# Performance work log

Measured on AMD Instinct MI355X. Metric: run time of the kernel, lower is better.

The kernel has to match this reference:

```python
import jax, jax.numpy as jnp
from jax import lax

D_MODEL = 2048
BATCH = 16
SEQ = 2048
DEPTH = 4
DEC_BATCH = 32
DEC_SEQ = 64
PAST_LEN = 2048

CHUNK = 64
N_A_LAYERS = DEPTH // 2
N_B_LAYERS = DEPTH - N_A_LAYERS
D_RNN = D_MODEL
RG_BLOCKS = 8
RG_BLOCK_W = D_RNN // RG_BLOCKS
CONV_W = 4
RG_C = 8.0
N_HEADS = 16
HEAD_DIM = D_MODEL // N_HEADS
LEFT_CHUNKS = 8
LEFT = LEFT_CHUNKS * CHUNK
BAND = LEFT + CHUNK
REL_CLIP = 128
D_FF = ((8 * D_MODEL // 3 + 255) // 256) * 256
EPS = 1e-6


def _rms_norm(x, g):
    xf = x.astype(jnp.float32)
    y = xf * lax.rsqrt(jnp.mean(xf * xf, axis=-1, keepdims=True) + EPS)
    return (y * g.astype(jnp.float32)).astype(x.dtype)


def _modulate(x, shift, scale):
    return x * (1 + scale[:, None, :]) + shift[:, None, :]


def _causal_conv(x, prev, w, b):
    if prev is None:
        prev = jnp.zeros((x.shape[0], CONV_W - 1, x.shape[2]), x.dtype)
    xp = jnp.concatenate([prev.astype(x.dtype), x], axis=1)
    S = x.shape[1]
    y = b + xp[:, 0:S] * w[0]
    for k in range(1, CONV_W):
        y = y + xp[:, k:k + S] * w[k]
    return y, xp[:, -(CONV_W - 1):]


def _lru_combine(left, right):
    a1, b1 = left
    a2, b2 = right
    return a1 * a2, a2 * b1 + b2


def _rg_lru(x, h0, w_a, b_a, w_i, b_i, lam, pos0):
    B, S, C = x.shape
    xb = x.reshape(B, S, RG_BLOCKS, RG_BLOCK_W)
    r = jax.nn.sigmoid(jnp.einsum('bsni,nij->bsnj', xb, w_a).reshape(B, S, C) + b_a)
    i = jax.nn.sigmoid(jnp.einsum('bsni,nij->bsnj', xb, w_i).reshape(B, S, C) + b_i)
    log_a = -RG_C * r.astype(jnp.float32) * jax.nn.softplus(-lam.astype(jnp.float32))
    a = jnp.exp(log_a)
    mult = jnp.sqrt(-jnp.expm1(2.0 * log_a))
    pos = pos0 + jnp.arange(S)
    mult = jnp.where((pos == 0)[None, :, None], 1.0, mult)
    u = mult * (i * x).astype(jnp.float32)
    a_cum, h = lax.associative_scan(_lru_combine, (a, u), axis=1)
    if h0 is not None:
        h = h + a_cum * h0.astype(jnp.float32)[:, None, :]
    return h.astype(x.dtype), h[:, -1]


def _recurrent_block(xn, conv_prev, h0, p, a, pos0):
    gate = jax.nn.gelu(xn @ p['rg_w_gate'][a])
    xb = xn @ p['rg_w_in'][a]
    xc, conv_new = _causal_conv(xb, conv_prev, p['rg_conv_w'][a], p['rg_conv_b'][a])
    h, h_last = _rg_lru(xc, h0, p['rg_w_a'][a], p['rg_b_a'][a], p['rg_w_i'][a], p['rg_b_i'][a],
                        p['rg_lambda'][a], pos0)
    return (h * gate) @ p['rg_w_out'][a], conv_new, h_last


def _band_attention(q, k_new, v_new, k_past, v_past, rel_table):
    B, S, H, Dh = q.shape
    n_chunks = -(-S // CHUNK)
    s_pad = n_chunks * CHUNK
    if k_past is not None:
        k_past = k_past[:, -LEFT:]
        v_past = v_past[:, -LEFT:]
    n_past = 0 if k_past is None else k_past.shape[1]

    def assemble(new, past):
        parts = [jnp.zeros((B, LEFT - n_past, H, Dh), new.dtype)]
        if past is not None:
            parts.append(past.astype(new.dtype))
        parts += [new, jnp.zeros((B, s_pad - S, H, Dh), new.dtype)]
        return jnp.concatenate(parts, axis=1)

    k_full = assemble(k_new, k_past)
    v_full = assemble(v_new, v_past)
    rows = jnp.arange(LEFT + s_pad)
    valid = (rows >= LEFT - n_past) & (rows < LEFT + S)
    q_blocks = jnp.pad(q, ((0, 0), (0, s_pad - S), (0, 0), (0, 0)))
    q_blocks = q_blocks.reshape(B, n_chunks, CHUNK, H, Dh).transpose(1, 0, 2, 3, 4)
    qi = jnp.arange(CHUNK)[:, None]
    kj = jnp.arange(BAND)[None, :]
    rel_idx = jnp.clip(LEFT + qi - kj, -REL_CLIP, REL_CLIP) + REL_CLIP
    bias = rel_table[rel_idx].astype(jnp.float32).transpose(2, 0, 1)
    scale = HEAD_DIM ** -0.5

    def one_chunk(args):
        qb, c = args
        start = c * CHUNK
        kb = lax.dynamic_slice_in_dim(k_full, start, BAND, axis=1)
        vb = lax.dynamic_slice_in_dim(v_full, start, BAND, axis=1)
        vmask = lax.dynamic_slice_in_dim(valid, start, BAND, axis=0)
        s = jnp.einsum('bqhd,bkhd->bhqk', qb, kb).astype(jnp.float32) * scale + bias
        s = jnp.where(vmask, s, -1e30)
        pr = jax.nn.softmax(s, axis=-1).astype(vb.dtype)
        return jnp.einsum('bhqk,bkhd->bqhd', pr, vb)

    out = lax.map(one_chunk, (q_blocks, jnp.arange(n_chunks)))
    return out.transpose(1, 0, 2, 3, 4).reshape(B, s_pad, H, Dh)[:, :S]


def _trunk(x, c, pos0, conv_state, rnn_state, k_cache, v_cache, p):
    B, S, _ = x.shape
    cs = jax.nn.silu(c)
    conv_out, rnn_out = [], []
    k_new = None
    v_new = None
    for layer in range(DEPTH):
        mod = cs @ p['ada_w'][layer] + p['ada_b'][layer]
        sh1, sc1, g1, sh2, sc2, g2 = jnp.split(mod, 6, axis=-1)
        if layer == N_A_LAYERS:
            kvn = _rms_norm(x, p['g_kv'])
            k_new = (kvn @ p['w_k']).reshape(B, S, N_HEADS, HEAD_DIM)
            v_new = (kvn @ p['w_v']).reshape(B, S, N_HEADS, HEAD_DIM)
        hn = _modulate(_rms_norm(x, p['g_mix'][layer]), sh1, sc1)
        if layer < N_A_LAYERS:
            cp = None if conv_state is None else conv_state[layer]
            h0 = None if rnn_state is None else rnn_state[layer]
            out, cst, hst = _recurrent_block(hn, cp, h0, p, layer, pos0)
            conv_out.append(cst)
            rnn_out.append(hst)
        else:
            bl = layer - N_A_LAYERS
            q = (hn @ p['w_q'][bl]).reshape(B, S, N_HEADS, HEAD_DIM)
            o = _band_attention(q, k_new, v_new, k_cache, v_cache, p['rel_bias'][bl])
            out = o.reshape(B, S, N_HEADS * HEAD_DIM) @ p['w_o'][bl]
        x = x + g1[:, None, :] * out
        hf = _modulate(_rms_norm(x, p['g_ffn'][layer]), sh2, sc2)
        ff = (jax.nn.silu(hf @ p['ffn_w1'][layer]) * (hf @ p['ffn_w3'][layer])) @ p['ffn_w2'][layer]
        x = x + g2[:, None, :] * ff
    y = _rms_norm(x, p['g_final'])
    return y, jnp.stack(conv_out), jnp.stack(rnn_out), k_new, v_new


def setup_inputs(seed: int = 0) -> dict:
    key = jax.random.key(seed)
    ks = iter(jax.random.split(key, 40))
    f32 = jnp.float32

    def nrm(shape, scale):
        return jax.random.normal(next(ks), shape, f32) * scale

    D = D_MODEL
    HHD = N_HEADS * HEAD_DIM
    l_cache = min(LEFT, PAST_LEN)
    u = jax.random.uniform(next(ks), (N_A_LAYERS, D_RNN), f32, 0.9, 0.999)
    a0 = u ** (1.0 / RG_C)
    rg_lambda = jnp.log(a0) - jnp.log1p(-a0)
    return {
        'x_prompt': nrm((BATCH, SEQ, D), 1.0),
        'x_sample': nrm((DEC_BATCH, DEC_SEQ, D), 1.0),
        'c_prompt': nrm((BATCH, D), 1.0),
        'c_sample': nrm((DEC_BATCH, D), 1.0),
        'state_conv': nrm((N_A_LAYERS, DEC_BATCH, CONV_W - 1, D_RNN), 1.0),
        'state_rnn': nrm((N_A_LAYERS, DEC_BATCH, D_RNN), 0.5),
        'cache_k': nrm((DEC_BATCH, l_cache, N_HEADS, HEAD_DIM), 1.0),
        'cache_v': nrm((DEC_BATCH, l_cache, N_HEADS, HEAD_DIM), 1.0),
        'ada_w': nrm((DEPTH, D, 6 * D), D ** -0.5),
        'ada_b': nrm((DEPTH, 6 * D), 0.02),
        'g_mix': 1.0 + nrm((DEPTH, D), 0.02),
        'g_ffn': 1.0 + nrm((DEPTH, D), 0.02),
        'rg_w_in': nrm((N_A_LAYERS, D, D_RNN), D ** -0.5),
        'rg_w_gate': nrm((N_A_LAYERS, D, D_RNN), D ** -0.5),
        'rg_conv_w': nrm((N_A_LAYERS, CONV_W, D_RNN), CONV_W ** -0.5),
        'rg_conv_b': nrm((N_A_LAYERS, D_RNN), 0.02),
        'rg_w_a': nrm((N_A_LAYERS, RG_BLOCKS, RG_BLOCK_W, RG_BLOCK_W), RG_BLOCK_W ** -0.5),
        'rg_b_a': nrm((N_A_LAYERS, D_RNN), 0.02),
        'rg_w_i': nrm((N_A_LAYERS, RG_BLOCKS, RG_BLOCK_W, RG_BLOCK_W), RG_BLOCK_W ** -0.5),
        'rg_b_i': nrm((N_A_LAYERS, D_RNN), 0.02),
        'rg_lambda': rg_lambda,
        'rg_w_out': nrm((N_A_LAYERS, D_RNN, D), D_RNN ** -0.5),
        'g_kv': 1.0 + nrm((D,), 0.02),
        'w_k': nrm((D, HHD), D ** -0.5),
        'w_v': nrm((D, HHD), D ** -0.5),
        'w_q': nrm((N_B_LAYERS, D, HHD), D ** -0.5),
        'w_o': nrm((N_B_LAYERS, HHD, D), HHD ** -0.5),
        'rel_bias': nrm((N_B_LAYERS, 2 * REL_CLIP + 1, N_HEADS), 0.5),
        'ffn_w1': nrm((DEPTH, D, D_FF), D ** -0.5),
        'ffn_w3': nrm((DEPTH, D, D_FF), D ** -0.5),
        'ffn_w2': nrm((DEPTH, D_FF, D), D_FF ** -0.5),
        'g_final': 1.0 + nrm((D,), 0.02),
    }


def reference(x_prompt, x_sample, c_prompt, c_sample, state_conv, state_rnn, cache_k, cache_v,
              ada_w, ada_b, g_mix, g_ffn, rg_w_in, rg_w_gate, rg_conv_w, rg_conv_b, rg_w_a, rg_b_a,
              rg_w_i, rg_b_i, rg_lambda, rg_w_out, g_kv, w_k, w_v, w_q, w_o, rel_bias,
              ffn_w1, ffn_w3, ffn_w2, g_final):
    p = {
        'ada_w': ada_w, 'ada_b': ada_b, 'g_mix': g_mix, 'g_ffn': g_ffn,
        'rg_w_in': rg_w_in, 'rg_w_gate': rg_w_gate, 'rg_conv_w': rg_conv_w, 'rg_conv_b': rg_conv_b,
        'rg_w_a': rg_w_a, 'rg_b_a': rg_b_a, 'rg_w_i': rg_w_i, 'rg_b_i': rg_b_i,
        'rg_lambda': rg_lambda, 'rg_w_out': rg_w_out, 'g_kv': g_kv, 'w_k': w_k, 'w_v': w_v,
        'w_q': w_q, 'w_o': w_o, 'rel_bias': rel_bias,
        'ffn_w1': ffn_w1, 'ffn_w3': ffn_w3, 'ffn_w2': ffn_w2, 'g_final': g_final,
    }
    y_prompt, conv_prompt, rnn_prompt, k_p, v_p = _trunk(x_prompt, c_prompt, 0, None, None, None, None, p)
    keep = min(LEFT, x_prompt.shape[1])
    k_prompt = k_p[:, -keep:]
    v_prompt = v_p[:, -keep:]
    y_sample, conv_sample, rnn_sample, k_sample, v_sample = _trunk(
        x_sample, c_sample, PAST_LEN, state_conv, state_rnn, cache_k, cache_v, p)
    return (y_prompt, y_sample, conv_prompt, rnn_prompt, k_prompt, v_prompt,
            conv_sample, rnn_sample, k_sample, v_sample)
```

## Files before the change

### kernel.hip

```cpp
#include <hip/hip_runtime.h>
#include <cstdio>
#include <cstdint>

typedef unsigned short bf16_t;
typedef short bf16x8 __attribute__((ext_vector_type(8)));
typedef float f32x4 __attribute__((ext_vector_type(4)));
typedef float f32x2 __attribute__((ext_vector_type(2)));
typedef unsigned u32x2 __attribute__((ext_vector_type(2)));
typedef unsigned u32x4 __attribute__((ext_vector_type(4)));
#define LAS __attribute__((address_space(3)))

constexpr int D = 2048, DFF = 5632, NH = 16, HD = 128;
constexpr int PB = 16, PS = 2048, SB = 32, SS = 64;
constexpr int TP = PB * PS;
constexpr int TS = SB * SS;
constexpr int T = TP + TS;
constexpr int NBB = PB + SB;
constexpr int MODW = 6 * D;
constexpr int LEFT = 512, BAND = 576, RELC = 128;
constexpr float EPS = 1e-6f;

constexpr size_t O_Y = 0;
constexpr int XPITCH = 2 * 2048;
constexpr size_t O_CONVP = (size_t)T * D;
// ... 657 lines not shown
            for (int i = 0; i < 5; ++i) { const int p = t2 + 512 * i; if (p < 67 * 32) px[i] = *reinterpret_cast<const bf16x8*>(xb + (mc + 61 + (p >> 5)) * D + cbase + 8 * (p & 31)); }
#pragma unroll
            for (int i = 0; i < 2; ++i) { const int p = t2 + 512 * i; pg[i] = *reinterpret_cast<const bf16x8*>(gin + (mc + 64 + (p >> 4)) * D + gcol + 8 * (p & 15)); } }
        f32x4 acc[4][2];
#pragma unroll
        for (int m = 0; m < 4; ++m) { acc[m][0] = (f32x4){0.f, 0.f, 0.f, 0.f}; acc[m][1] = (f32x4){0.f, 0.f, 0.f, 0.f}; }
#pragma unroll
        for (int ks = 0; ks < 8; ++ks) { bf16x8 af[4];
#pragma unroll
            for (int m = 0; m < 4; ++m) af[m] = *reinterpret_cast<const bf16x8*>(XC + (16 * m + fr) * XP + 32 * ks + 8 * fq);
#pragma unroll
            for (int m = 0; m < 4; ++m) { acc[m][0] = __builtin_amdgcn_mfma_f32_16x16x32_bf16(af[m], Bf[0][ks], acc[m][0], 0, 0, 0); acc[m][1] = __builtin_amdgcn_mfma_f32_16x16x32_bf16(af[m], Bf[1][ks], acc[m][1], 0, 0, 0); } }
#pragma unroll
        for (int m = 0; m < 4; ++m)
#pragma unroll
            for (int rgi = 0; rgi < 4; ++rgi) { const int tok = 16 * m + 4 * fq + rgi;
                const float xcv = bf2f(XC[tok * XP + chl]);
                const float r = __builtin_amdgcn_rcpf(1.f + __expf(-(acc[m][0][rgi] + ba))), ig = __builtin_amdgcn_rcpf(1.f + __expf(-(acc[m][1][rgi] + bi)));
                const float av = __builtin_amdgcn_exp2f(r * c8l); const float x2 = r * c2;
                float mult = __builtin_amdgcn_sqrtf(small_x ? neg_expm1_series(x2) : neg_expm1(x2)); if (pos0 && c == 0 && tok == 0) mult = 1.f;
                acc[m][0][rgi] = av; acc[m][1][rgi] = mult * ig * xcv; }
#pragma unroll
        for (int m = 0; m < 4; ++m) {
            float A = 1.f, B = 0.f;
#pragma unroll
            for (int rgi = 0; rgi < 4; ++rgi) { B = acc[m][0][rgi] * B + acc[m][1][rgi]; A *= acc[m][0][rgi]; }
            { const float Ap = bperm(A, a16), Bp = bperm(B, a16); if (fq >= 1) { B = A * Bp + B; A = A * Ap; } }
            { const float Ap = bperm(A, a32), Bp = bperm(B, a32); if (fq >= 2) { B = A * Bp + B; A = A * Ap; } }
            float Ae = bperm(A, a16), Be = bperm(B, a16); if (fq == 0) { Ae = 1.f; Be = 0.f; }
            const float At = bperm(A, a48), Bt = bperm(B, a48);
            float h = Ae * H + Be; H = At * H + Bt;
#pragma unroll
            for (int rgi = 0; rgi < 4; ++rgi) { h = acc[m][0][rgi] * h + acc[m][1][rgi]; acc[m][1][rgi] = h; } }
#pragma unroll
        for (int m = 0; m < 4; ++m)
#pragma unroll
            for (int rgi = 0; rgi < 4; ++rgi) { bf16_t* gp = GT + (16 * m + 4 * fq + rgi) * GP + 16 * wid + fr; *gp = (bf16_t)f2bf(acc[m][1][rgi] * bf2f(*gp)); }
        if (!more && fq == 0) rnn_out[ch] = H;
        __syncthreads();
#pragma unroll
        for (int i = 0; i < 2; ++i) { const int p = tid + 512 * i, row = p >> 4, pc = p & 15; *(u32x4*)(hgo + (mc + row) * D + gcol + 8 * pc) = *(const u32x4*)(GT + row * GP + 8 * pc); }
        __syncthreads();
        if (more) {
#pragma unroll
            for (int i = 0; i < 5; ++i) { const int p = t2 + 512 * i; if (p < 67 * 32) *reinterpret_cast<bf16x8*>(XB + (p >> 5) * XP + 8 * (p & 31)) = px[i]; }
#pragma unroll
            for (int i = 0; i < 2; ++i) { const int p = t2 + 512 * i; *reinterpret_cast<bf16x8*>(GT + (p >> 4) * GP + 8 * (p & 15)) = pg[i]; }
            __syncthreads(); }
    }
    __syncthreads();
}

__device__ __forceinline__ void rglru_phase(char* lds, const bf16_t* xb, const bf16_t* gin, bf16_t* hgo, const bf16_t* wai, const float* cw, const float* cb, const float* b_a, const float* b_i, const float* lam,
                                            const float* sconv, const float* srnn, float* rnnp, float* rnns, int vcu, int G, int tid) {
    for (int uu = vcu; uu < (PB + SB) * 16; uu += G) { const bool samp = uu >= PB * 16; const int u = samp ? uu - PB * 16 : uu; const int b = u >> 4, n = (u >> 1) & 7, hf = u & 1;
        rg_unit(lds, xb, gin, hgo, wai + (size_t)n * 512 * 256, cw, cb, b_a, b_i, lam, samp ? sconv + (size_t)b * 3 * D : nullptr, samp ? srnn + (size_t)b * D : nullptr, (samp ? rnns : rnnp) + (size_t)b * D,
                samp ? (size_t)TP + (size_t)b * SS : (size_t)b * PS, samp ? 1 : PS / 64, n * 256, hf, !samp, tid); }
}
}

constexpr int NWAVES = 8;
constexpr int RING_BYTES = 139264;
constexpr int MISC_OFF = RING_BYTES + 320;
constexpr int LDS_BYTES = 159744;
static_assert(EPI_LDS_OFF >= MISC_OFF + 256 && EPI_LDS_OFF + 2 * EPI_LDS_HALF <= LDS_BYTES, "epilogue prefetch area inside the LDS allocation");
using pg8::bf16_t;

__device__ __forceinline__ float lane_xor_f(float v, int lane4) { return __int_as_float(__builtin_amdgcn_ds_bpermute(lane4, __float_as_int(v))); }
__device__ __forceinline__ float wave_sum(float v, int lane) {
#pragma unroll
    for (int o = 1; o < 64; o <<= 1) v += lane_xor_f(v, (lane ^ o) << 2);
    return v;
}
__device__ __forceinline__ float wave_max(float v, int lane) {
#pragma unroll
    for (int o = 1; o < 64; o <<= 1) v = fmaxf(v, lane_xor_f(v, (lane ^ o) << 2));
    return v;
}

struct Args { const float* in[32]; float* out; unsigned char* ws; };
typedef const __attribute__((address_space(4))) unsigned char* kaptr_t;
__device__ __forceinline__ kaptr_t ka_fresh() { kaptr_t ka = (kaptr_t)__builtin_amdgcn_kernarg_segment_ptr(); asm volatile("" : "+s"(ka)); return ka; }
__device__ __forceinline__ const float* arg_in(kaptr_t ka, int i) { return *(const float* const __attribute__((address_space(4)))*)(ka + 8 * i); }
__device__ __forceinline__ float* arg_out(kaptr_t ka) { return *(float* const __attribute__((address_space(4)))*)(ka + 8 * 32); }
__device__ __forceinline__ unsigned char* arg_ws(kaptr_t ka) { return *(unsigned char* const __attribute__((address_space(4)))*)(ka + 8 * 33); }
#define GAS __attribute__((address_space(1)))
struct TItem { const GAS float* W; GAS bf16_t* WT; const GAS float* kscale  ; int K, N, mode, off, item; };
__device__ __forceinline__ void t_load(const TItem& t, float (&v)[32], int lane) {
    const int nblk = t.N / 32, kb = t.item / nblk, nb = t.item % nblk; const GAS float* p = t.W + (size_t)(64 * kb + (lane >> 5)) * t.N + 32 * nb + (lane & 31);
#pragma unroll
    for (int i = 0; i < 32; ++i) v[i] = p[(size_t)(2 * i) * t.N];
    if (t.kscale) { const GAS float* ks = t.kscale + 64 * kb + (lane >> 5);
#pragma unroll
        for (int i = 0; i < 32; ++i) v[i] *= ks[2 * i]; }
}
__device__ __forceinline__ void t_finish(const TItem& t, const float (&v)[32], LAS float* scr, int lane) {
    const int nblk = t.N / 32, kb = t.item / nblk, nb = t.item % nblk, k0 = 64 * kb, n0 = 32 * nb;
#pragma unroll
    for (int i = 0; i < 32; ++i) scr[(2 * i + (lane >> 5)) * 33 + (lane & 31)] = v[i];
    LDS_WAIT(); asm volatile("" ::: "memory");
    const int c = lane & 7;
#pragma unroll
    for (int j = 0; j < 4; ++j) { const int n = (lane >> 3) + 8 * j; const LAS float* s = scr + (8 * c) * 33 + n;
        u32x4 o; o.x = pk2(s[0 * 33], s[1 * 33]); o.y = pk2(s[2 * 33], s[3 * 33]); o.z = pk2(s[4 * 33], s[5 * 33]); o.w = pk2(s[6 * 33], s[7 * 33]);
        const int nc = n0 + n; const int drow = t.mode == 0 ? t.off + nc : (t.mode == 1 ? ((nc >> 7) * 256 + (nc & 127) + t.off) : (2 * nc + t.off));
        *(GAS u32x4*)(t.WT + (size_t)drow * t.K + k0 + 8 * c) = o; }
}
constexpr int T_IB = 2048;
constexpr int T_I13 = 32 * (DFF / 32);
constexpr int T_I2 = (DFF / 64) * 64;
constexpr int T_S0 = 6 * T_IB, T_S1 = T_S0 + 4 * T_IB, T_S2 = T_S1 + 2 * T_IB, T_S3 = T_S2 + 32 * 32, T_S4 = T_S3 + 8 * T_I13, T_S5 = T_S4 + 4 * T_I2;
__device__ __forceinline__ TItem t_decode(kaptr_t ka, int it) {
    unsigned char* ws = arg_ws(ka); TItem t; t.kscale = nullptr;
    if (it < T_S0) { const int mi = it / T_IB, l = mi / 3, ty = mi % 3;
        t.W = (const GAS float*)((ty == 0 ? arg_in(ka, 13) : (ty == 1 ? arg_in(ka, 12) : arg_in(ka, 21))) + (size_t)l * D * D); t.WT = (GAS bf16_t*)(ty == 2 ? (bf16_t*)(ws + WS_WRGO) + (size_t)l * D * D : (bf16_t*)(ws + WS_WGI) + (size_t)l * 2 * D * D);
        t.K = D; t.N = D; t.mode = 0; t.off = ty == 1 ? D : 0; t.item = it % T_IB; }
    else if (it < T_S1) { const int q = it - T_S0, mi = q / T_IB, l = mi >> 1, ty = mi & 1;
        t.W = (const GAS float*)((ty == 0 ? arg_in(ka, 25) : arg_in(ka, 26)) + (size_t)l * D * D); t.WT = (GAS bf16_t*)((bf16_t*)(ws + (ty == 0 ? WS_WQ : WS_WO)) + (size_t)l * D * D); t.K = D; t.N = D; t.mode = 0; t.off = 0; t.item = q % T_IB; }
    else if (it < T_S2) { const int q = it - T_S1, ty = q / T_IB;
        t.W = (const GAS float*)(ty == 0 ? arg_in(ka, 23) : arg_in(ka, 24)); t.WT = (GAS bf16_t*)((bf16_t*)(ws + WS_WKV)); t.kscale = (const GAS float*)arg_in(ka, 22);     t.K = D; t.N = D; t.mode = 0; t.off = ty == 0 ? 0 : D; t.item = q % T_IB; }
    else if (it < T_S3) { const int q = it - T_S2, mi = q / 32, ln = mi >> 1, ty = mi & 1;
        t.W = (const GAS float*)((ty == 0 ? arg_in(ka, 16) : arg_in(ka, 18)) + (size_t)ln * 256 * 256); t.WT = (GAS bf16_t*)((bf16_t*)(ws + WS_WAI) + (size_t)ln * 512 * 256); t.K = 256; t.N = 256; t.mode = 2; t.off = ty; t.item = q % 32; }
    else if (it < T_S4) { const int q = it - T_S3, mi = q / T_I13, l = mi >> 1, ty = mi & 1;
        t.W = (const GAS float*)((ty == 0 ? arg_in(ka, 28) : arg_in(ka, 29)) + (size_t)l * D * DFF); t.WT = (GAS bf16_t*)((bf16_t*)(ws + WS_W13) + (size_t)l * 2 * DFF * D); t.K = D; t.N = DFF; t.mode = 1; t.off = ty * 128; t.item = q % T_I13; }
    else { const int q = it - T_S4, l = q / T_I2;
        t.W = (const GAS float*)(arg_in(ka, 30) + (size_t)l * DFF * D); t.WT = (GAS bf16_t*)((bf16_t*)(ws + WS_W2) + (size_t)l * D * DFF); t.K = DFF; t.N = D; t.mode = 0; t.off = 0; t.item = q % T_I2; }
    return t;
}
__device__ __forceinline__ void p0_weights(kaptr_t ka, LAS unsigned char* lds, int gw, int NGW, int wave, int lane) {
    LAS float* scr0 = (LAS float*)(lds + wave * 16896); LAS float* scr1 = scr0 + 64 * 33;
    for (int it = 2 * gw; it < T_S5; it += 2 * NGW) {
        const TItem t0 = t_decode(ka, it), t1 = t_decode(ka, it + 1);
        float v0[32], v1[32];
        t_load(t0, v0, lane); t_load(t1, v1, lane);
        t_finish(t0, v0, scr0, lane); t_finish(t1, v1, scr1, lane);
        LDS_WAIT(); asm volatile("" ::: "memory");
    }
}

__device__ __forceinline__ void p0_cache(const float* __restrict__ ck, const float* __restrict__ cv, bf16_t* __restrict__ KS, bf16_t* __restrict__ VS, int gw, int NGW, int lane) {
    constexpr int STEPS = SB * LEFT * D / 512;
    for (int it0 = 4 * gw; it0 < 2 * STEPS; it0 += 4 * NGW) {
        f32x4 x0[4], x1[4];
#pragma unroll
        for (int u = 0; u < 4; ++u) { const int it = it0 + u; const bool isv = it >= STEPS; const size_t e = (size_t)(isv ? it - STEPS : it) * 512 + lane * 8; const float* src = (isv ? cv : ck) + e; x0[u] = *(const f32x4*)src; x1[u] = *(const f32x4*)(src + 4); }
#pragma unroll
        for (int u = 0; u < 4; ++u) { const int it = it0 + u; const bool isv = it >= STEPS; const size_t e = (size_t)(isv ? it - STEPS : it) * 512 + lane * 8;
            const size_t bj = e >> 11, col = e & (D - 1), b = bj >> 9, j = bj & (LEFT - 1);
            u32x4 w; w.x = pk2(x0[u][0], x0[u][1]); w.y = pk2(x0[u][2], x0[u][3]); w.z = pk2(x1[u][0], x1[u][1]); w.w = pk2(x1[u][2], x1[u][3]);
            *(u32x4*)((isv ? VS : KS) + (b * BAND + j) * D + col) = w; }
    }
}

__device__ __forceinline__ void p0_mod(const float* __restrict__ c_p, const float* __restrict__ c_s, const float* __restrict__ ada_w, const float* __restrict__ ada_b, float* __restrict__ mod, LAS unsigned char* lds, int vcu, int G, int tid) {
    LAS float* cs = (LAS float*)lds;
    LAS float* red = (LAS float*)lds;
    const int cp = tid & 31, ks = tid >> 5, lane = tid & 63, wv = tid >> 6;
    for (int item = vcu; item < 4 * 192; item += G) {
        const int l = item / 192, j0 = (item % 192) * 64;
        f32x2 acc[NBB];
#pragma unroll
        for (int bb = 0; bb < NBB; ++bb) acc[bb] = (f32x2){0.f, 0.f};
        for (int kc = 0; kc < 8; ++kc) {
            __syncthreads();
#pragma unroll 4
            for (int i = 0; i < 24; ++i) { const int idx = tid + 512 * i, bb = idx >> 8, kk = idx & 255; const float c = bb < PB ? c_p[bb * D + kc * 256 + kk] : c_s[(bb - PB) * D + kc * 256 + kk]; cs[kk * NBB + bb] = c / (1.0f + __expf(-c)); }
            __syncthreads();
            f32x2 w2[16];
            const float* wp = ada_w + ((size_t)l * D + kc * 256 + ks * 16) * MODW + j0 + 2 * cp;
#pragma unroll
            for (int i = 0; i < 16; ++i) w2[i] = *(const f32x2*)(wp + (size_t)i * MODW);
#pragma unroll
            for (int i = 0; i < 16; ++i) { const LAS f32x4* cr = (const LAS f32x4*)(cs + (ks * 16 + i) * NBB);
#pragma unroll
                for (int q = 0; q < 12; ++q) { const f32x4 c4 = cr[q];
#pragma unroll
                    for (int e = 0; e < 4; ++e) acc[4 * q + e] += w2[i] * c4[e]; } }
        }
#pragma unroll
        for (int bb = 0; bb < NBB; ++bb) {
            { auto r = __builtin_amdgcn_permlane32_swap(__float_as_uint(acc[bb][0]), __float_as_uint(acc[bb][0]), false, false); acc[bb][0] = __uint_as_float(r[0]) + __uint_as_float(r[1]); }
            { auto r = __builtin_amdgcn_permlane32_swap(__float_as_uint(acc[bb][1]), __float_as_uint(acc[bb][1]), false, false); acc[bb][1] = __uint_as_float(r[0]) + __uint_as_float(r[1]); } }
        __syncthreads();
        if (lane < 32) {
#pragma unroll
            for (int bb = 0; bb < NBB; ++bb) { red[(wv * 96 + 2 * bb) * 32 + lane] = acc[bb][0]; red[(wv * 96 + 2 * bb + 1) * 32 + lane] = acc[bb][1]; } }
        __syncthreads();
#pragma unroll
        for (int i = 0; i < 6; ++i) { const int o = tid + 512 * i, bb = o >> 6, col = o & 63, v = 2 * bb + (col & 1), c2 = col >> 1; float s = ada_b[l * MODW + j0 + col];
#pragma unroll
            for (int w = 0; w < 8; ++w) s += red[(w * 96 + v) * 32 + c2];
            mod[((size_t)l * NBB + bb) * MODW + j0 + col] = s; }
    }
    __syncthreads();
}

__device__ __forceinline__ void gm_tables(const float* __restrict__ g_mix, const float* __restrict__ g_ffn, const float* __restrict__ mod, float* __restrict__ gm, int gtid, int nthreads) {
    for (int e = gtid; e < 8 * NBB * (D / 4); e += nthreads) { const int k4 = e % (D / 4), b = (e / (D / 4)) % NBB, i = e / ((D / 4) * NBB), l = i >> 1;
        const f32x4 g = *(const f32x4*)((i & 1 ? g_ffn : g_mix) + (size_t)l * D + 4 * k4), sc = *(const f32x4*)(mod + ((size_t)l * NBB + b) * MODW + (i & 1 ? 4 * D : D) + 4 * k4);
        *(f32x4*)(gm + ((size_t)i * NBB + b) * D + 4 * k4) = g * (sc + 1.0f); }
}
__device__ __forceinline__ void norm0_pass(const float* __restrict__ xp_, const float* __restrict__ xs_, bf16_t* __restrict__ X, bf16_t* __restrict__ xg, const float* __restrict__ g, const float* __restrict__ mod0, pg8::ssq_t* __restrict__ ssq0, int gw, int NGW, int lane) {
    for (int m0 = gw; m0 < T; m0 += 2 * NGW) {
        const int m1 = m0 + NGW; const bool two = m1 < T; const int mb = two ? m1 : m0;
        const f32x4* xr0 = (const f32x4*)(m0 < TP ? xp_ + (size_t)m0 * D : xs_ + (size_t)(m0 - TP) * D) + lane;
        const f32x4* xr1 = (const f32x4*)(mb < TP ? xp_ + (size_t)mb * D : xs_ + (size_t)(mb - TP) * D) + lane;
        f32x4 v0[8], v1[8];
#pragma unroll
        for (int j = 0; j < 8; ++j) { v0[j] = xr0[64 * j]; v1[j] = xr1[64 * j]; }
#pragma unroll
        for (int r = 0; r < 2; ++r) { if (r == 1 && !two) break; const int m = r ? m1 : m0; const f32x4* v = r ? v1 : v0; float ss = 0.f;
#pragma unroll
            for (int j = 0; j < 8; ++j) ss += (v[j][0] * v[j][0] + v[j][1] * v[j][1]) + (v[j][2] * v[j][2] + v[j][3] * v[j][3]);
            ss = wave_sum(ss, lane); if (lane == 0) ssq0[m] = pg8::ssq_fix(ss);
            const int bb = row_bb(m); const f32x4* gp = (const f32x4*)g + lane; const f32x4* sc = (const f32x4*)(mod0 + (size_t)bb * MODW + D) + lane;
            u32x2* xc = (u32x2*)(X + (size_t)m * XPITCH) + lane; u32x2* o = (u32x2*)(xg + (size_t)m * D) + lane;
#pragma unroll
            for (int j = 0; j < 8; ++j) { { u32x2 w; w.x = pk2(v[j][0], v[j][1]); w.y = pk2(v[j][2], v[j][3]); xc[64 * j] = w; } const f32x4 z = v[j] * (gp[64 * j] * (sc[64 * j] + 1.0f)); u32x2 w; w.x = pk2(z[0], z[1]); w.y = pk2(z[2], z[3]); o[64 * j] = w; } }
    }
}
__device__ __forceinline__ void shw_tile(const float* __restrict__ sh, const bf16_t* __restrict__ Wt, float* __restrict__ dst, int N, int n0, int lane) {
    const int fr = lane & 15, fq = lane >> 4;
    f32x4 acc[3][4];
#pragma unroll
    for (int m = 0; m < 3; ++m)
#pragma unroll
        for (int j = 0; j < 4; ++j) acc[m][j] = (f32x4){0.f, 0.f, 0.f, 0.f};
    const float* ap = sh + (size_t)fr * MODW + 8 * fq; const bf16_t* bp = Wt + (size_t)(n0 + fr) * D + 8 * fq;
#pragma unroll 4
    for (int k0 = 0; k0 < D; k0 += 32) { bf16x8 af[3], bfr[4];
#pragma unroll
        for (int m = 0; m < 3; ++m) { const f32x4 x0 = *(const f32x4*)(ap + (size_t)(16 * m) * MODW + k0), x1 = *(const f32x4*)(ap + (size_t)(16 * m) * MODW + k0 + 4); u32x4 w; w.x = pk2(x0[0], x0[1]); w.y = pk2(x0[2], x0[3]); w.z = pk2(x1[0], x1[1]); w.w = pk2(x1[2], x1[3]); af[m] = *reinterpret_cast<bf16x8*>(&w); }
#pragma unroll
        for (int j = 0; j < 4; ++j) bfr[j] = *reinterpret_cast<const bf16x8*>(bp + (size_t)(16 * j) * D + k0);
#pragma unroll
        for (int m = 0; m < 3; ++m)
#pragma unroll
            for (int j = 0; j < 4; ++j) acc[m][j] = __builtin_amdgcn_mfma_f32_16x16x32_bf16(af[m], bfr[j], acc[m][j], 0, 0, 0); }
#pragma unroll
    for (int m = 0; m < 3; ++m)
#pragma unroll
        for (int j = 0; j < 4; ++j)
#pragma unroll
            for (int r = 0; r < 4; ++r) dst[(size_t)(16 * m + 4 * fq + r) * N + n0 + 16 * j + fr] = acc[m][j][r];
}
__device__ __forceinline__ void shw_phase(const float* __restrict__ mod, unsigned char* ws, int vcu, int G, int wave, int lane) {
    float* shw = (float*)(ws + WS_SHW);
    for (int t = vcu + G * wave; t < 896; t += G * NWAVES) {
        if (t < 128) { const int l = t >> 6, n0 = (t & 63) * 64; shw_tile(mod + (size_t)l * NBB * MODW, (const bf16_t*)(ws + WS_WGI) + (size_t)l * 2 * D * D, shw + SHW_GI + (size_t)l * NBB * 2 * D, 2 * D, n0, lane); }
        else if (t < 192) { const int bl = (t - 128) >> 5, n0 = ((t - 128) & 31) * 64; shw_tile(mod + (size_t)(2 + bl) * NBB * MODW, (const bf16_t*)(ws + WS_WQ) + (size_t)bl * D * D, shw + SHW_Q + (size_t)bl * NBB * D, D, n0, lane); }
        else { const int q = t - 192, l = q / 176, n0 = (q % 176) * 64; shw_tile(mod + (size_t)l * NBB * MODW + 3 * D, (const bf16_t*)(ws + WS_W13) + (size_t)l * 2 * DFF * D, shw + SHW_13 + (size_t)l * NBB * 2 * DFF, 2 * DFF, n0, lane); }
    }
}
__device__ __forceinline__ void final_pass(float* Y, const float* __restrict__ g, const pg8::ssq_t* __restrict__ ssq, int gw, int NGW, int lane) {
    for (int m0 = gw; m0 < T; m0 += 2 * NGW) {
        const int m1 = m0 + NGW; const bool two = m1 < T; const int mb = two ? m1 : m0;
        const u32x2* x0 = (const u32x2*)((const bf16_t*)(Y + (size_t)m0 * D) + D) + lane; const u32x2* x1 = (const u32x2*)((const bf16_t*)(Y + (size_t)mb * D) + D) + lane; const f32x4* gp = (const f32x4*)g + lane;
        u32x2 v0[8], v1[8];
#pragma unroll
        for (int j = 0; j < 8; ++j) { v0[j] = x0[64 * j]; v1[j] = x1[64 * j]; }
        const float r0 = pg8::rstd_of(ssq[m0]), r1 = pg8::rstd_of(ssq[mb]);
        asm volatile("s_waitcnt vmcnt(0)" ::: "memory");
        f32x4* y0 = (f32x4*)(Y + (size_t)m0 * D) + lane; f32x4* y1 = (f32x4*)(Y + (size_t)mb * D) + lane;
#pragma unroll
        for (int j = 0; j < 8; ++j) { const f32x4 xv = {__uint_as_float(v0[j].x << 16), __uint_as_float(v0[j].x & 0xffff0000u), __uint_as_float(v0[j].y << 16), __uint_as_float(v0[j].y & 0xffff0000u)}; y0[64 * j] = (xv * r0) * gp[64 * j]; }
        if (two) {
#pragma unroll
            for (int j = 0; j < 8; ++j) { const f32x4 xv = {__uint_as_float(v1[j].x << 16), __uint_as_float(v1[j].x & 0xffff0000u), __uint_as_float(v1[j].y << 16), __uint_as_float(v1[j].y & 0xffff0000u)}; y1[64 * j] = (xv * r1) * gp[64 * j]; } }
    }
}

#define fresh_tid() ({ int l_; asm volatile("v_mbcnt_lo_u32_b32 %0, -1, 0\n\tv_mbcnt_hi_u32_b32 %0, -1, %0" : "=v"(l_)); (wave_s_ << 6) | l_; })
__device__ __forceinline__ int fresh_s(int v) { asm volatile("" : "+s"(v)); return v; }
#define WSP(off) ((bf16_t*)(arg_ws(ka) + (off)))

__global__ void __launch_bounds__(NWAVES * 64, 2) mega_fwd(Args a_unused) {
    extern __shared__ __attribute__((aligned(16))) unsigned char lds_raw[];
    LAS unsigned char* lds = (LAS unsigned char*)lds_raw;
    const int G_ = gridDim.x, bx_ = blockIdx.x; const int wave_s_ = __builtin_amdgcn_readfirstlane((int)threadIdx.x >> 6);
#define G (fresh_s(G_))
#define bx (fresh_s(bx_))
#define TID (fresh_tid())
#define LANE (fresh_tid() & 63)
#define WAVE (__builtin_amdgcn_readfirstlane(fresh_tid() >> 6))
#define VCU ((G % 8 == 0) ? (bx % 8) * (G / 8) + bx / 8 : bx)
#define GW (VCU * NWAVES + WAVE)
#define NGW (G * NWAVES)
    for (int u = TID; u < (LDS_BYTES - RING_BYTES) / 4; u += NWAVES * 64) ((LAS unsigned*)(lds + RING_BYTES))[u] = 0u;
    __syncthreads();
    XcdBarrier bar;
    { kaptr_t ka = ka_fresh(); bar = xcd_barrier_post((unsigned*)(arg_ws(ka) + WS_CTL) + CW_BAR, (volatile LAS unsigned*)(lds + MISC_OFF) + 8); }
#define GRID_BAR() do { XcdBarrier b2_ = bar; __attribute__((address_space(1))) unsigned* gb_ = (__attribute__((address_space(1))) unsigned*)bar.bar; asm volatile("" : "+s"(gb_), "+s"(b2_.x)); b2_.bar = (unsigned*)gb_; xcd_barrier(b2_); } while (0)

    { kaptr_t ka = ka_fresh(); pg8::ssq_t* sq = (pg8::ssq_t*)(arg_ws(ka) + WS_SSQ);
      for (int i = VCU * (NWAVES * 64) + TID; i < 9 * T; i += G * NWAVES * 64) sq[i] = 0ull; }
    { kaptr_t ka = ka_fresh(); p0_weights(ka, lds, GW, NGW, WAVE, LANE); }
    { kaptr_t ka = ka_fresh(); p0_cache(arg_in(ka, 6), arg_in(ka, 7), WSP(WS_KS), WSP(WS_VS), GW, NGW, LANE); }
    __syncthreads();
    { kaptr_t ka = ka_fresh(); p0_mod(arg_in(ka, 2), arg_in(ka, 3), arg_in(ka, 8), arg_in(ka, 9), (float*)(arg_ws(ka) + WS_MOD), lds, VCU, G, TID); }
    GRID_BAR();

    { kaptr_t ka = ka_fresh(); const float* mod = (const float*)(arg_ws(ka) + WS_MOD);
      gm_tables(arg_in(ka, 10), arg_in(ka, 11), mod, (float*)(arg_ws(ka) + WS_GM), VCU * (NWAVES * 64) + TID, G * NWAVES * 64); }
    { kaptr_t ka = ka_fresh(); shw_phase((const float*)(arg_ws(ka) + WS_MOD), arg_ws(ka), VCU, G, WAVE, LANE); }
    { kaptr_t ka = ka_fresh();
      norm0_pass(arg_in(ka, 0), arg_in(ka, 1), (bf16_t*)(arg_out(ka) + O_Y) + D, WSP(WS_HN), arg_in(ka, 10), (const float*)(arg_ws(ka) + WS_MOD), (pg8::ssq_t*)(arg_ws(ka) + WS_SSQ), GW, NGW, LANE); }
    GRID_BAR();

#define SSQP(i) ((pg8::ssq_t*)(arg_ws(ka) + WS_SSQ) + (size_t)(i) * T)
#define GMP(i) ((const float*)(arg_ws(ka) + WS_GM) + (size_t)(i) * NBB * D)
#define MODL(l) ((const float*)(arg_ws(ka) + WS_MOD) + (size_t)(l) * NBB * MODW)
#define SHWP(off) ((const float*)(arg_ws(ka) + WS_SHW) + (off))
#pragma unroll 1
    for (int l = 0; l < 4; ++l) {
        if (l < 2) {
            { kaptr_t ka = ka_fresh(); float* out = arg_out(ka);
              pg8::Gemm g{WSP(WS_HN), WSP(WS_WGI) + (size_t)l * 2 * D * D, T, 2 * D, D}; pg8::ORD_GI S; S.init(T, 2 * D, G, bx);
              pg8::EpiGateInP E{WSP(WS_BA), WSP(WS_BB), out + O_CONVP + (size_t)l * PB * 3 * D, out + O_CONVS + (size_t)l * SB * 3 * D, SSQP(2 * l), SHWP(SHW_GI + (size_t)l * NBB * 2 * D)};
              pg8::gemm_phase<pg8::EpiGateInP, pg8::ORD_GI, true, true>(lds, g, S, E, TID); }
            GRID_BAR();
            { kaptr_t ka = ka_fresh(); float* out = arg_out(ka);
              rg::rglru_phase((char*)lds_raw, WSP(WS_BB), WSP(WS_BA), WSP(WS_HN), WSP(WS_WAI) + (size_t)l * 8 * 512 * 256, arg_in(ka, 14) + (size_t)l * 4 * D, arg_in(ka, 15) + (size_t)l * D, arg_in(ka, 17) + (size_t)l * D, arg_in(ka, 19) + (size_t)l * D,
                              arg_in(ka, 20) + (size_t)l * D, arg_in(ka, 4) + (size_t)l * SB * 3 * D, arg_in(ka, 5) + (size_t)l * SB * D, out + O_RNNP + (size_t)l * PB * D, out + O_RNNS + (size_t)l * SB * D, VCU, G, TID); }
            GRID_BAR();
            { kaptr_t ka = ka_fresh();
              pg8::Gemm g{WSP(WS_HN), WSP(WS_WRGO) + (size_t)l * D * D, T, D, D}; pg8::ORD_R S; S.init(T, D, G, bx);
              pg8::EpiResidP E{(bf16_t*)(arg_out(ka) + O_Y) + D, MODL(l) + 2 * D, WSP(WS_BA), GMP(2 * l + 1), SSQP(2 * l + 1)};
              pg8::gemm_phase<pg8::EpiResidP, pg8::ORD_R, true, true>(lds, g, S, E, TID); }
        } else {
            if (l == 2) { kaptr_t ka = ka_fresh();
              pg8::Gemm g{(bf16_t*)(arg_out(ka) + O_Y) + D, WSP(WS_WKV), T, 2 * D, D, XPITCH}; pg8::ORD_KV S; S.init(T, 2 * D, G, bx);
              pg8::EpiKVP E{WSP(WS_BB), WSP(WS_BC), WSP(WS_KS), WSP(WS_VS), arg_out(ka), SSQP(4)};
              pg8::gemm_phase<pg8::EpiKVP, pg8::ORD_KV, true, true>(lds, g, S, E, TID); }
            { kaptr_t ka = ka_fresh();
              pg8::Gemm g{WSP(WS_HN), WSP(WS_WQ) + (size_t)(l - 2) * D * D, T, D, D}; pg8::ORD_Q S; S.init(T, D, G, bx);
              pg8::EpiQP E{WSP(WS_HID), SSQP(2 * l), SHWP(SHW_Q + (size_t)(l - 2) * NBB * D)};
              pg8::gemm_phase<pg8::EpiQP, pg8::ORD_Q, true, true>(lds, g, S, E, TID); }
            GRID_BAR();
            { kaptr_t ka = ka_fresh();
              att::attn_phase((char*)lds_raw, WSP(WS_HID), WSP(WS_HN), WSP(WS_BB), WSP(WS_BC), WSP(WS_KS), WSP(WS_VS), arg_in(ka, 27) + (size_t)(l - 2) * (2 * RELC + 1) * NH, VCU, G, TID); }
            GRID_BAR();
            { kaptr_t ka = ka_fresh();
              pg8::Gemm g{WSP(WS_HN), WSP(WS_WO) + (size_t)(l - 2) * D * D, T, D, D}; pg8::ORD_R S; S.init(T, D, G, bx);
              pg8::EpiResidP E{(bf16_t*)(arg_out(ka) + O_Y) + D, MODL(l) + 2 * D, WSP(WS_BA), GMP(2 * l + 1), SSQP(2 * l + 1)};
// ... 38 lines not shown
```

Measured before the change: 13.18 ms.

## Compute adaLN modulation GEMV on MFMA with split-bf16 emulation and prefetch

The adaLN modulation projection (SiLU(c) times ada_w for all 48 sequences) moves from scalar fp32 FMAs to bf16 MFMA 32x32x16. Each fp32 operand is split into hi and lo bf16 parts, and three MFMAs per tile recover near-fp32 accuracy. Weight and conditioning loads are double-buffered across k-chunks so the next chunk's global loads overlap the current MFMA work. The cost is extra split/pack arithmetic, an LDS staging pass padded to 64 rows, and a small accuracy difference from dropping the lo×lo term.

```diff
diff --git a/kernel.hip b/kernel.hip
--- a/kernel.hip
+++ b/kernel.hip
@@ -833,44 +833,64 @@
     }
 }
 
+#define WG_BAR() do { asm volatile("s_waitcnt lgkmcnt(0)" ::: "memory"); __builtin_amdgcn_s_barrier(); asm volatile("" ::: "memory"); } while (0)
 __device__ __forceinline__ void p0_mod(const float* __restrict__ c_p, const float* __restrict__ c_s, const float* __restrict__ ada_w, const float* __restrict__ ada_b, float* __restrict__ mod, LAS unsigned char* lds, int vcu, int G, int tid) {
-    LAS float* cs = (LAS float*)lds;
+    constexpr int AP = 264;
+    LAS unsigned short* Ahi = (LAS unsigned short*)lds; LAS unsigned short* Alo = Ahi + 64 * AP;
     LAS float* red = (LAS float*)lds;
-    const int cp = tid & 31, ks = tid >> 5, lane = tid & 63, wv = tid >> 6;
+    const int lane = tid & 63, wv = tid >> 6, n32 = lane & 31, kg = lane >> 5, sb = tid >> 5, sk = (tid & 31) * 8;
     for (int item = vcu; item < 4 * 192; item += G) {
         const int l = item / 192, j0 = (item % 192) * 64;
-        f32x2 acc[NBB];
-#pragma unroll
-        for (int bb = 0; bb < NBB; ++bb) acc[bb] = (f32x2){0.f, 0.f};
-        for (int kc = 0; kc < 8; ++kc) {
-            __syncthreads();
-#pragma unroll 4
-            for (int i = 0; i < 24; ++i) { const int idx = tid + 512 * i, bb = idx >> 8, kk = idx & 255; const float c = bb < PB ? c_p[bb * D + kc * 256 + kk] : c_s[(bb - PB) * D + kc * 256 + kk]; cs[kk * NBB + bb] = c / (1.0f + __expf(-c)); }
-            __syncthreads();
-            f32x2 w2[16];
-            const float* wp = ada_w + ((size_t)l * D + kc * 256 + ks * 16) * MODW + j0 + 2 * cp;
-#pragma unroll
-            for (int i = 0; i < 16; ++i) w2[i] = *(const f32x2*)(wp + (size_t)i * MODW);
-#pragma unroll
-            for (int i = 0; i < 16; ++i) { const LAS f32x4* cr = (const LAS f32x4*)(cs + (ks * 16 + i) * NBB);
-#pragma unroll
-                for (int q = 0; q < 12; ++q) { const f32x4 c4 = cr[q];
-#pragma unroll
-                    for (int e = 0; e < 4; ++e) acc[4 * q + e] += w2[i] * c4[e]; } }
+        att::f32x16 acc[2][2];
+#pragma unroll
+        for (int nb = 0; nb < 2; ++nb)
+#pragma unroll
+            for (int mb = 0; mb < 2; ++mb) acc[nb][mb] = att::f32x16{};
+        const float* wbase = ada_w + ((size_t)l * D + 32 * wv + 8 * kg) * MODW + j0 + n32;
+        const float* cb0 = c_p + sb * D + sk; const float* cb1 = c_s + sb * D + sk; const float* cb2 = c_s + (16 + sb) * D + sk;
+        f32x4 cr[3][2]; float wa[32], wb[32];
+#define MOD_LOADC(kc) do { cr[0][0] = *(const f32x4*)(cb0 + (kc) * 256); cr[0][1] = *(const f32x4*)(cb0 + (kc) * 256 + 4); cr[1][0] = *(const f32x4*)(cb1 + (kc) * 256); cr[1][1] = *(const f32x4*)(cb1 + (kc) * 256 + 4); \
+                           cr[2][0] = *(const f32x4*)(cb2 + (kc) * 256); cr[2][1] = *(const f32x4*)(cb2 + (kc) * 256 + 4); } while (0)
+#define MOD_LOADW(dst, kc) do { _Pragma("unroll") for (int q = 0; q < 4; ++q) { _Pragma("unroll") for (int i = 0; i < 8; ++i) dst[q * 8 + i] = wbase[(size_t)((kc) * 256 + 16 * (q >> 1) + i) * MODW + 32 * (q & 1)]; } } while (0)
+#define MOD_STAGE() do { WG_BAR(); \
+            _Pragma("unroll") for (int g = 0; g < 3; ++g) { u32x4 h4, l4; \
+                _Pragma("unroll") for (int p = 0; p < 4; ++p) { const float x0 = cr[g][p >> 1][2 * (p & 1)], x1 = cr[g][p >> 1][2 * (p & 1) + 1]; \
+                    const float s0 = x0 * __builtin_amdgcn_rcpf(1.0f + __expf(-x0)), s1 = x1 * __builtin_amdgcn_rcpf(1.0f + __expf(-x1)); \
+                    const unsigned u0 = __float_as_uint(s0) & 0xffff0000u, u1 = __float_as_uint(s1) & 0xffff0000u; \
+                    h4[p] = (u0 >> 16) | u1; l4[p] = pk2(s0 - __uint_as_float(u0), s1 - __uint_as_float(u1)); } \
+                *(LAS u32x4*)(Ahi + (sb + 16 * g) * AP + sk) = h4; *(LAS u32x4*)(Alo + (sb + 16 * g) * AP + sk) = l4; } \
+            *(LAS u32x4*)(Ahi + (sb + 48) * AP + sk) = (u32x4){0u, 0u, 0u, 0u}; *(LAS u32x4*)(Alo + (sb + 48) * AP + sk) = (u32x4){0u, 0u, 0u, 0u}; \
+            WG_BAR(); } while (0)
+#define MOD_COMPUTE(w) do { _Pragma("unroll") for (int ks2 = 0; ks2 < 2; ++ks2) { bf16x8 ah[2], al[2]; \
+                _Pragma("unroll") for (int mb = 0; mb < 2; ++mb) { const int off = (32 * mb + n32) * AP + 32 * wv + 16 * ks2 + 8 * kg; ah[mb] = *(const LAS bf16x8*)(Ahi + off); al[mb] = *(const LAS bf16x8*)(Alo + off); } \
+                _Pragma("unroll") for (int nb = 0; nb < 2; ++nb) { u32x4 bh4, bl4; \
+                    _Pragma("unroll") for (int p = 0; p < 4; ++p) { const float w0 = w[(ks2 * 2 + nb) * 8 + 2 * p], w1 = w[(ks2 * 2 + nb) * 8 + 2 * p + 1]; \
+                        const unsigned u0 = __float_as_uint(w0) & 0xffff0000u, u1 = __float_as_uint(w1) & 0xffff0000u; bh4[p] = (u0 >> 16) | u1; bl4[p] = pk2(w0 - __uint_as_float(u0), w1 - __uint_as_float(u1)); } \
+                    const bf16x8 bh = *reinterpret_cast<const bf16x8*>(&bh4), bl = *reinterpret_cast<const bf16x8*>(&bl4); \
+                    _Pragma("unroll") for (int mb = 0; mb < 2; ++mb) { acc[nb][mb] = __builtin_amdgcn_mfma_f32_32x32x16_bf16(ah[mb], bh, acc[nb][mb], 0, 0, 0); \
+                        acc[nb][mb] = __builtin_amdgcn_mfma_f32_32x32x16_bf16(ah[mb], bl, acc[nb][mb], 0, 0, 0); acc[nb][mb] = __builtin_amdgcn_mfma_f32_32x32x16_bf16(al[mb], bh, acc[nb][mb], 0, 0, 0); } } } } while (0)
+        MOD_LOADC(0); MOD_LOADW(wa, 0);
+#pragma unroll
+        for (int kc2 = 0; kc2 < 4; ++kc2) {
+            MOD_STAGE(); MOD_LOADC(2 * kc2 + 1); MOD_LOADW(wb, 2 * kc2 + 1); MOD_COMPUTE(wa);
+            MOD_STAGE(); if (kc2 < 3) { MOD_LOADC(2 * kc2 + 2); MOD_LOADW(wa, 2 * kc2 + 2); } MOD_COMPUTE(wb);
         }
-#pragma unroll
-        for (int bb = 0; bb < NBB; ++bb) {
-            { auto r = __builtin_amdgcn_permlane32_swap(__float_as_uint(acc[bb][0]), __float_as_uint(acc[bb][0]), false, false); acc[bb][0] = __uint_as_float(r[0]) + __uint_as_float(r[1]); }
-            { auto r = __builtin_amdgcn_permlane32_swap(__float_as_uint(acc[bb][1]), __float_as_uint(acc[bb][1]), false, false); acc[bb][1] = __uint_as_float(r[0]) + __uint_as_float(r[1]); } }
-        __syncthreads();
-        if (lane < 32) {
-#pragma unroll
-            for (int bb = 0; bb < NBB; ++bb) { red[(wv * 96 + 2 * bb) * 32 + lane] = acc[bb][0]; red[(wv * 96 + 2 * bb + 1) * 32 + lane] = acc[bb][1]; } }
-        __syncthreads();
-#pragma unroll
-        for (int i = 0; i < 6; ++i) { const int o = tid + 512 * i, bb = o >> 6, col = o & 63, v = 2 * bb + (col & 1), c2 = col >> 1; float s = ada_b[l * MODW + j0 + col];
-#pragma unroll
-            for (int w = 0; w < 8; ++w) s += red[(w * 96 + v) * 32 + c2];
+#undef MOD_LOADC
+#undef MOD_LOADW
+#undef MOD_STAGE
+#undef MOD_COMPUTE
+        WG_BAR();
+#pragma unroll
+        for (int nb = 0; nb < 2; ++nb)
+#pragma unroll
+            for (int mb = 0; mb < 2; ++mb)
+#pragma unroll
+                for (int r = 0; r < (mb ? 8 : 16); ++r) { const int m = 32 * mb + (r & 3) + 8 * (r >> 2) + 4 * kg; red[(wv * NBB + m) * 64 + 32 * nb + n32] = acc[nb][mb][r]; }
+        WG_BAR();
+#pragma unroll
+        for (int i = 0; i < 6; ++i) { const int o = tid + 512 * i, bb = o >> 6, col = o & 63; float s = ada_b[l * MODW + j0 + col];
+#pragma unroll
+            for (int w = 0; w < 8; ++w) s += red[(w * NBB + bb) * 64 + col];
             mod[((size_t)l * NBB + bb) * MODW + j0 + col] = s; }
     }
     __syncthreads();
```

Result: no change. 13.10 ms (-0.7%).
